# Kernel optimization log

Hardware: AMD Instinct MI355X
Metric: run time of the kernel (lower is better)

Reference implementation:

```python
import jax, jax.numpy as jnp
from jax import lax

D_MODEL = 1024
BATCH = 1
SEQ = 16384
DEPTH = 2
DEC_BATCH = 128
DEC_SEQ = 4
PAST_LEN = 16384

N_MIXERS = 2
N_ATTN_LAYERS = (DEPTH + 1) // 2
N_GLA_LAYERS = DEPTH // 2
HEAD_DIM = 64
N_Q_HEADS = D_MODEL // HEAD_DIM
N_KV_HEADS = 4
GROUP = N_Q_HEADS // N_KV_HEADS
WINDOW = 128
ATTN_BLOCK = 128
GLA_HEADS = 4
GLA_DK = (D_MODEL // 2) // GLA_HEADS
GLA_DV = D_MODEL // GLA_HEADS
GLA_GATE_RANK = 16
GLA_TAU = 16.0
GLA_CHUNK = 64
D_FF = 4 * D_MODEL
ALPHA = (2.0 * DEPTH) ** 0.25
BETA = (8.0 * DEPTH) ** -0.25
LN_EPS = 1e-5


F32 = jnp.float32


def _layernorm(x, g, b):
    xf = x.astype(F32)
    mu = jnp.mean(xf, axis=-1, keepdims=True)
    var = jnp.mean(jnp.square(xf - mu), axis=-1, keepdims=True)
    return ((xf - mu) * lax.rsqrt(var + LN_EPS) * g.astype(F32) + b.astype(F32)).astype(x.dtype)


def _adaln(c, w_mod, b_mod):
    mod = jax.nn.silu(c) @ w_mod + b_mod
    shift, scale, gate = jnp.split(mod, 3, axis=-1)
    return shift[:, None, :], scale[:, None, :], gate[:, None, :]


def _alibi_slopes():
    h = jnp.arange(1, N_Q_HEADS + 1, dtype=F32)
    return jnp.exp2(-8.0 * h / N_Q_HEADS).reshape(N_KV_HEADS, GROUP)


def _attend(q, k, v, qpos, kpos, sinks):
    s = jnp.einsum('bntkgd,bnskd->bnkgts', q, k).astype(F32) * (HEAD_DIM ** -0.5)
    dist = qpos[:, :, None] - kpos[:, None, :]
    valid = (dist >= 0) & (dist <= WINDOW) & (kpos[:, None, :] >= 0)
    slopes = _alibi_slopes()
    s = s - slopes[:, :, None, None] * dist[None, :, None, None].astype(F32)
    s = jnp.where(valid[None, :, None, None], s, -jnp.inf)
    sink = jnp.broadcast_to(sinks.astype(F32).reshape(N_KV_HEADS, GROUP, 1, 1), s.shape[:-1] + (1,))
    p = jax.nn.softmax(jnp.concatenate([s, sink], axis=-1), axis=-1)[..., :-1]
    return jnp.einsum('bnkgts,bnskd->bntkgd', p.astype(v.dtype), v)


def _attn_mixer(h, w_in, w_out, sinks, cache_k, cache_v, pos0):
    B, L, _ = h.shape
    qkv = h @ w_in
    nq, nkv = N_Q_HEADS * HEAD_DIM, N_KV_HEADS * HEAD_DIM
    q, k, v = jnp.split(qkv, [nq, nq + nkv], axis=-1)
    q = q.reshape(B, L, N_KV_HEADS, GROUP, HEAD_DIM)
    k = k.reshape(B, L, N_KV_HEADS, HEAD_DIM)
    v = v.reshape(B, L, N_KV_HEADS, HEAD_DIM)
    if cache_k is None:
        nb = L // ATTN_BLOCK
        qb = q.reshape(B, nb, ATTN_BLOCK, N_KV_HEADS, GROUP, HEAD_DIM)
        kb = k.reshape(B, nb, ATTN_BLOCK, N_KV_HEADS, HEAD_DIM)
        vb = v.reshape(B, nb, ATTN_BLOCK, N_KV_HEADS, HEAD_DIM)
        padw = ((0, 0), (1, 0), (0, 0), (0, 0), (0, 0))
        kk = jnp.concatenate([jnp.pad(kb, padw)[:, :-1], kb], axis=2)
        vv = jnp.concatenate([jnp.pad(vb, padw)[:, :-1], vb], axis=2)
        qpos = pos0 + jnp.arange(L, dtype=jnp.int32).reshape(nb, ATTN_BLOCK)
        kpos = jnp.concatenate([qpos - ATTN_BLOCK, qpos], axis=1)
        o = _attend(qb, kk, vv, qpos, kpos, sinks)
        w = min(WINDOW, L)
        new_k, new_v = k[:, L - w:], v[:, L - w:]
    else:
        W = cache_k.shape[1]
        kk = jnp.concatenate([cache_k.astype(k.dtype), k], axis=1)
        vv = jnp.concatenate([cache_v.astype(v.dtype), v], axis=1)
        qpos = (pos0 + jnp.arange(L, dtype=jnp.int32))[None]
        kpos = (pos0 - W + jnp.arange(W + L, dtype=jnp.int32))[None]
        o = _attend(q[:, None], kk[:, None], vv[:, None], qpos, kpos, sinks)
        new_k, new_v = kk[:, L:], vv[:, L:]
    o = o.reshape(B, L, nq) @ w_out
    return o, new_k, new_v


def _gla_chunked(q, k, v, lg, S0):
    B, L, H, dk = q.shape
    C = min(GLA_CHUNK, L)
    pad = (-L) % C
    n = (L + pad) // C

    def blk(a):
        a = jnp.pad(a.astype(F32), ((0, 0), (0, pad), (0, 0), (0, 0)))
        return a.reshape(B, n, C, H, a.shape[-1])

    q, k, v, lg = blk(q), blk(k), blk(v), blk(lg)
    b = jnp.cumsum(lg, axis=2)
    qd = q * jnp.exp(b)
    kd = k * jnp.exp(-b)
    causal = jnp.tril(jnp.ones((C, C), dtype=bool))
    A = jnp.where(causal, jnp.einsum('bnthk,bnshk->bnhts', qd, kd), 0.0)
    o_intra = jnp.einsum('bnhts,bnshv->bnthv', A, v)
    bC = b[:, :, -1]
    kdec = k * jnp.exp(bC[:, :, None] - b)

    def step(S, inp):
        qd_c, kdec_c, v_c, bC_c = inp
        o_c = jnp.einsum('bthk,bhkv->bthv', qd_c, S)
        S = jnp.exp(bC_c)[..., None] * S + jnp.einsum('bthk,bthv->bhkv', kdec_c, v_c)
        return S, o_c

    S, o_inter = lax.scan(step, S0.astype(F32),
                          (jnp.moveaxis(qd, 1, 0), jnp.moveaxis(kdec, 1, 0),
                           jnp.moveaxis(v, 1, 0), jnp.moveaxis(bC, 1, 0)))
    o = o_intra + jnp.moveaxis(o_inter, 0, 1)
    return o.reshape(B, n * C, H, -1)[:, :L], S


def _gla_mixer(h, w_in, w_gate_up, b_gate, norm_g, w_out, S0):
    B, L, _ = h.shape
    nk, nv = GLA_HEADS * GLA_DK, GLA_HEADS * GLA_DV
    proj = h @ w_in
    q, k, v, r, gdown = jnp.split(proj, [nk, 2 * nk, 2 * nk + nv, 2 * nk + 2 * nv], axis=-1)
    lg = jax.nn.log_sigmoid((gdown @ w_gate_up + b_gate).astype(F32)) / GLA_TAU
    q = q.reshape(B, L, GLA_HEADS, GLA_DK) * (GLA_DK ** -0.5)
    k = k.reshape(B, L, GLA_HEADS, GLA_DK)
    v = v.reshape(B, L, GLA_HEADS, GLA_DV)
    lg = lg.reshape(B, L, GLA_HEADS, GLA_DK)
    if S0 is None:
        S0 = jnp.zeros((B, GLA_HEADS, GLA_DK, GLA_DV), F32)
    o, S = _gla_chunked(q, k, v, lg, S0)
    o = o * lax.rsqrt(jnp.mean(jnp.square(o), axis=-1, keepdims=True) + LN_EPS) * norm_g.astype(F32)
    o = o.reshape(B, L, nv) * jax.nn.silu(r.astype(F32))
    return o.astype(h.dtype) @ w_out, S


def _mlp(h, w1, w2):
    return jnp.square(jax.nn.relu(h @ w1)) @ w2


def _trunk(x, c, caches_k, caches_v, states, pos0, w_mod, b_mod, ln_g, ln_b,
           attn_w_in, attn_w_out, attn_sinks, gla_w_in, gla_w_gate_up, gla_b_gate,
           gla_norm_g, gla_w_out, mlp_w1, mlp_w2):
    new_k, new_v, new_s = [], [], []
    for i in range(DEPTH):
        j = i // N_MIXERS
        shift, scale, gate = _adaln(c, w_mod[i, 0], b_mod[i, 0])
        h = x * (1.0 + scale) + shift
        if i % N_MIXERS == 0:
            ck = None if caches_k is None else caches_k[j]
            cv = None if caches_v is None else caches_v[j]
            out, kn, vn = _attn_mixer(h, attn_w_in[j], attn_w_out[j], attn_sinks[j], ck, cv, pos0)
            new_k.append(kn)
            new_v.append(vn)
        else:
            s0 = None if states is None else states[j]
            out, sn = _gla_mixer(h, gla_w_in[j], gla_w_gate_up[j], gla_b_gate[j],
                                 gla_norm_g[j], gla_w_out[j], s0)
            new_s.append(sn)
        x = _layernorm(ALPHA * x + gate * out, ln_g[i, 0], ln_b[i, 0])
        shift, scale, gate = _adaln(c, w_mod[i, 1], b_mod[i, 1])
        out = _mlp(x * (1.0 + scale) + shift, mlp_w1[i], mlp_w2[i])
        x = _layernorm(ALPHA * x + gate * out, ln_g[i, 1], ln_b[i, 1])
    return x, jnp.stack(new_k), jnp.stack(new_v), jnp.stack(new_s)


def setup_inputs(seed: int = 0) -> dict:
    key = jax.random.key(seed)
    ks = jax.random.split(key, 24)
    nrm = jax.random.normal
    win = min(WINDOW, PAST_LEN)
    nq, nkv = N_Q_HEADS * HEAD_DIM, N_KV_HEADS * HEAD_DIM
    nk, nv = GLA_HEADS * GLA_DK, GLA_HEADS * GLA_DV
    attn_cols = nq + 2 * nkv
    gla_cols = 2 * nk + 2 * nv + GLA_GATE_RANK
    attn_col_scale = jnp.concatenate([jnp.ones((nq + nkv,), F32), jnp.full((nkv,), BETA, F32)])
    gla_col_scale = jnp.concatenate([jnp.ones((2 * nk,), F32), jnp.full((nv,), BETA, F32),
                                     jnp.ones((nv + GLA_GATE_RANK,), F32)])
    return {
        "x_prompt": nrm(ks[0], (BATCH, SEQ, D_MODEL), F32),
        "x_sample": nrm(ks[1], (DEC_BATCH, DEC_SEQ, D_MODEL), F32),
        "cache_k": nrm(ks[2], (N_ATTN_LAYERS, DEC_BATCH, win, N_KV_HEADS, HEAD_DIM), F32),
        "cache_v": nrm(ks[3], (N_ATTN_LAYERS, DEC_BATCH, win, N_KV_HEADS, HEAD_DIM), F32),
        "state_gla": nrm(ks[4], (N_GLA_LAYERS, DEC_BATCH, GLA_HEADS, GLA_DK, GLA_DV), F32),
        "c_prompt": nrm(ks[5], (BATCH, D_MODEL), F32),
        "c_sample": nrm(ks[6], (DEC_BATCH, D_MODEL), F32),
        "w_mod": nrm(ks[7], (DEPTH, 2, D_MODEL, 3 * D_MODEL), F32) * D_MODEL ** -0.5,
        "b_mod": nrm(ks[8], (DEPTH, 2, 3 * D_MODEL), F32) * 0.02,
        "ln_g": 1.0 + 0.02 * nrm(ks[9], (DEPTH, 2, D_MODEL), F32),
        "ln_b": 0.02 * nrm(ks[10], (DEPTH, 2, D_MODEL), F32),
        "attn_w_in": nrm(ks[11], (N_ATTN_LAYERS, D_MODEL, attn_cols), F32) * D_MODEL ** -0.5 * attn_col_scale,
        "attn_w_out": nrm(ks[12], (N_ATTN_LAYERS, nq, D_MODEL), F32) * nq ** -0.5 * BETA,
        "attn_sinks": nrm(ks[13], (N_ATTN_LAYERS, N_Q_HEADS), F32),
        "gla_w_in": nrm(ks[14], (N_GLA_LAYERS, D_MODEL, gla_cols), F32) * D_MODEL ** -0.5 * gla_col_scale,
        "gla_w_gate_up": nrm(ks[15], (N_GLA_LAYERS, GLA_GATE_RANK, nk), F32) * GLA_GATE_RANK ** -0.5,
        "gla_b_gate": 0.1 * nrm(ks[16], (N_GLA_LAYERS, nk), F32),
        "gla_norm_g": 1.0 + 0.02 * nrm(ks[17], (N_GLA_LAYERS, GLA_DV), F32),
        "gla_w_out": nrm(ks[18], (N_GLA_LAYERS, nv, D_MODEL), F32) * nv ** -0.5 * BETA,
        "mlp_w1": nrm(ks[19], (DEPTH, D_MODEL, D_FF), F32) * D_MODEL ** -0.5,
        "mlp_w2": nrm(ks[20], (DEPTH, D_FF, D_MODEL), F32) * D_FF ** -0.5 * BETA,
    }


def reference(x_prompt, x_sample, cache_k, cache_v, state_gla, c_prompt, c_sample,
              w_mod, b_mod, ln_g, ln_b, attn_w_in, attn_w_out, attn_sinks,
              gla_w_in, gla_w_gate_up, gla_b_gate, gla_norm_g, gla_w_out, mlp_w1, mlp_w2):
    y_prompt, k_p, v_p, s_p = _trunk(
        x_prompt, c_prompt, None, None, None, 0, w_mod, b_mod, ln_g, ln_b,
        attn_w_in, attn_w_out, attn_sinks, gla_w_in, gla_w_gate_up, gla_b_gate,
        gla_norm_g, gla_w_out, mlp_w1, mlp_w2)
    y_sample, k_s, v_s, s_s = _trunk(
        x_sample, c_sample, cache_k, cache_v, state_gla, PAST_LEN, w_mod, b_mod, ln_g, ln_b,
        attn_w_in, attn_w_out, attn_sinks, gla_w_in, gla_w_gate_up, gla_b_gate,
        gla_norm_g, gla_w_out, mlp_w1, mlp_w2)
    return (y_prompt, y_sample, k_p, v_p, s_p, k_s, v_s, s_s)
```

## Files before the change

### kernel.hip

```cpp
#include <hip/hip_runtime.h>
#include <hip/hip_cooperative_groups.h>
#include <cstdio>
#include <cstdint>
namespace cg = cooperative_groups;

#define LAS __attribute__((address_space(3)))
typedef unsigned short bf16_t;
typedef short bf16x8 __attribute__((ext_vector_type(8)));
typedef float f32x4 __attribute__((ext_vector_type(4)));
typedef unsigned u32x4 __attribute__((ext_vector_type(4)));
typedef unsigned u32x2 __attribute__((ext_vector_type(2)));

constexpr int D = 1024, LP = 16384, NSEQ = 128, LS = 4, RS = NSEQ * LS, R = LP + RS;
constexpr int CPAD = 256, MODN = 12288;
constexpr int NQKV = 1536, GLAN = 3088, GLANP = 3328, DFF = 4096;
constexpr float ALPHA = 1.4142135623730951f;
constexpr float LN_EPS = 1e-5f;
constexpr int NPH = 19;
constexpr int LDS_BYTES = 131072 + 1024;

constexpr size_t O_Y = 0, O_KP = 17301504, O_VP = 17334272, O_GP = 17367040, O_KS = 17498112, O_VS = 21692416, O_GS = 25886720;
constexpr size_t WS_WT_AIN = 0;
constexpr size_t WS_WT_AOUT = WS_WT_AIN + (size_t)NQKV * D * 2;
constexpr size_t WS_WT_GIN = WS_WT_AOUT + (size_t)D * D * 2;
constexpr size_t WS_WT_GOUT = WS_WT_GIN + (size_t)GLANP * D * 2;
constexpr size_t WS_WT_W1 = WS_WT_GOUT + (size_t)D * D * 2;
constexpr size_t WS_WT_W2 = WS_WT_W1 + (size_t)2 * DFF * D * 2;
constexpr size_t WS_MOD = WS_WT_W2 + (size_t)2 * DFF * D * 2;
constexpr size_t WS_CMAT = WS_MOD + (size_t)CPAD * MODN * 4;
constexpr size_t WS_H = WS_CMAT + (size_t)CPAD * D * 2;
constexpr size_t WS_GST = WS_H + (size_t)R * D * 2;
constexpr size_t WS_PART = WS_GST;
constexpr size_t WS_GDEC = WS_GST + (size_t)64 * 4 * 256 * 128 * 4;
constexpr size_t WS_BIG = WS_GDEC + (size_t)64 * 4 * 128 * 4;
constexpr size_t WS_CTL = WS_BIG + (size_t)R * DFF * 2;
constexpr size_t CTL_BYTES = 16384;
constexpr size_t WS_STATS = WS_CTL + CTL_BYTES;
constexpr size_t WS_END = WS_STATS + (size_t)R * 8;

struct Params {
    const float* in[21];
    float* out;
    unsigned char* ws;
    int ph_lo, ph_hi;
};

typedef __bf16 bf16x2_t __attribute__((ext_vector_type(2)));
typedef float f32x2_t __attribute__((ext_vector_type(2)));
__device__ __forceinline__ unsigned cvt_pk_bf16(float lo, float hi) { const f32x2_t v = {lo, hi}; const bf16x2_t r = __builtin_convertvector(v, bf16x2_t); return __builtin_bit_cast(unsigned, r); }
__device__ __forceinline__ float bf2f(bf16_t b) { return __builtin_bit_cast(float, (unsigned)b << 16); }
__device__ __forceinline__ float bflo(unsigned u) { return __builtin_bit_cast(float, u << 16); }
__device__ __forceinline__ float bfhi(unsigned u) { return __builtin_bit_cast(float, u & 0xffff0000u); }
__device__ __forceinline__ int tidx() { int t = threadIdx.x; asm volatile("" : "+v"(t)); return t; }
// ... 81 lines not shown
        const int row0 = u.pm * BM + wr * 64 + fr, col0 = u.pn * BM + wc * 32 + 8 * fq;
#pragma unroll
        for (int ai = 0; ai < 2; ++ai)
#pragma unroll
            for (int m = 0; m < 4; ++m) { bf16_t* rowp = O + (size_t)(row0 + ai * HALF + m * 16) * ldc + col0;
#pragma unroll
                for (int bj = 0; bj < 2; ++bj) { f32x4 v0 = acc[ai][bj][m][0], v1 = acc[ai][bj][m][1];
                    if (act) {
#pragma unroll
                        for (int e = 0; e < 4; ++e) { float a = fmaxf(v0[e], 0.f), b = fmaxf(v1[e], 0.f); v0[e] = a * a; v1[e] = b * b; } }
                    u32x4 o; o[0] = cvt_pk_bf16(v0[0], v0[1]); o[1] = cvt_pk_bf16(v0[2], v0[3]); o[2] = cvt_pk_bf16(v1[0], v1[1]); o[3] = cvt_pk_bf16(v1[2], v1[3]);
                    *(u32x4*)(rowp + bj * HALF) = o; } }
    }
};
struct EpiResid {
    static constexpr bool PERM = false;
    float* Y; const float* X0; const float* X1; const float* gate; float* part; float* dry; const float* lg; const float* lb; const float* stats;
    __device__ __forceinline__ void operator()(const f32x4 (&acc)[2][2][4][2], const Unit& u, int wr, int wc, int fr, int fq) const {
        const int row0 = u.pm * BM + wr * 64 + fr, col0 = u.pn * BM + wc * 32 + 4 * fq;
        if (u.ks >= 0) {
            float* pb = part + ((size_t)u.ks * RS + (row0 - LP)) * D + col0;
#pragma unroll
            for (int ai = 0; ai < 2; ++ai)
#pragma unroll
                for (int m = 0; m < 4; ++m)
#pragma unroll
                    for (int bj = 0; bj < 2; ++bj)
#pragma unroll
                        for (int n = 0; n < 2; ++n) *(f32x4*)(pb + (size_t)(ai * HALF + m * 16) * D + bj * HALF + n * 16) = acc[ai][bj][m][n];
            return;
        }
#pragma unroll
        for (int bj = 0; bj < 2; ++bj)
#pragma unroll
            for (int n = 0; n < 2; ++n) {
                const int col = col0 + bj * HALF + n * 16;
                const f32x4 g = *(const f32x4*)(gate + col);
                f32x4 lgv = (f32x4){1.f, 1.f, 1.f, 1.f}, lbv = (f32x4){0.f, 0.f, 0.f, 0.f};
                if (lg) { lgv = *(const f32x4*)(lg + col); lbv = *(const f32x4*)(lb + col); }
#pragma unroll
                for (int r8 = 0; r8 < 8; ++r8) {
                    const int row = row0 + (r8 >> 2) * HALF + (r8 & 3) * 16;
                    f32x4 x = *(const f32x4*)(X0 + (size_t)row * D + col);
                    if (lg) { const float2 st = *(const float2*)(stats + 2 * (size_t)row); x = (x - st.x) * st.y * lgv + lbv; }
                    float* yr = dry ? dry + (size_t)(row & 4095) * D : Y + (size_t)row * D;
                    *(f32x4*)(yr + col) = x * ALPHA + g * acc[r8 >> 2][bj][r8 & 3][n]; } }
    }
};

template <class Epi, class Sched>
__device__ __forceinline__ void gemm_phase(LAS unsigned char* lds, const Gemm g, const Sched& S, const Epi& E) {
    const int tid = tidx(), wid = __builtin_amdgcn_readfirstlane(tid >> 6), lane = tid & 63, wr = wid >> 2, wc = wid & 3, fr = lane & 15, fq = lane >> 4;
    const int K = g.K;
    unsigned voffA[2], voffB[2];
#pragma unroll
    for (int i = 0; i < 2; ++i) { int Rr, C; stage_rc(tid * 16 + i * 8192, Rr, C); const int Rb = Epi::PERM ? ((Rr & ~31) + perm32(Rr & 31)) : Rr;
        voffA[i] = (unsigned)(Rr * K + C) * 2u; voffB[i] = (unsigned)(Rb * K + C) * 2u; }
    const size_t kstep = (size_t)(BK * 2);
    const size_t hstep = (size_t)HALF * K * 2;
    const size_t tstep = 2 * hstep;
    const unsigned ldsw = (unsigned)wid * 1024u;
// ... 146 lines not shown
#pragma unroll 2
    for (int row = wg * 8 + wave; row < R; row += nwg * 8) {
        const float* xr = row < LP ? p.in[0] + (size_t)row * D : p.in[1] + (size_t)(row - LP) * D;
        const float* mr = mod + (size_t)crow_of(row) * MODN;
#pragma unroll
        for (int k = 0; k < 4; ++k) { const int col = k * 256 + lane * 4;
            const f32x4 x = *(const f32x4*)(xr + col);
            f32x4 sh = sh0[k], sc = sc0[k];
            if (row >= LP) { sh = *(const f32x4*)(mr + col); sc = *(const f32x4*)(mr + 1024 + col) + 1.f; }
            const f32x4 h = x * sc + sh;
            u32x2 o; o[0] = cvt_pk_bf16(h[0], h[1]); o[1] = cvt_pk_bf16(h[2], h[3]);
            *(u32x2*)(H + (size_t)row * D + col) = o; }
    }
}

__device__ __forceinline__ void phase_ln(const Params& p, int lnidx, int nset, int nsplit, int gset, int wg, int nwg, bool dry = false) {
    const int tid = tidx(), lane = tid & 63, wave = tid >> 6;
    const float* mod = (const float*)(p.ws + WS_MOD);
    bf16_t* H = (bf16_t*)(p.ws + WS_H);
    float* stats = (float*)(p.ws + WS_STATS);
    float* Y = p.out;
    const float* g = p.in[9] + lnidx * D; const float* b = p.in[10] + lnidx * D;
    f32x4 gv[4], bv[4];
#pragma unroll
    for (int k = 0; k < 4; ++k) { gv[k] = *(const f32x4*)(g + k * 256 + lane * 4); bv[k] = *(const f32x4*)(b + k * 256 + lane * 4); }
    f32x4 gm[4], bm[4];
#pragma unroll
    for (int k = 0; k < 4; ++k) { gm[k] = gv[k]; bm[k] = bv[k];
        if (nset >= 0) { const f32x4 sh = *(const f32x4*)(mod + nset * 3072 + k * 256 + lane * 4), sc = *(const f32x4*)(mod + nset * 3072 + 1024 + k * 256 + lane * 4) + 1.f;
            gm[k] = gv[k] * sc; bm[k] = bv[k] * sc + sh; } }
    const int rstep = nwg * 8;
    f32x4 nv[4];
    { const int row0 = wg * 8 + wave;
#pragma unroll
      for (int k = 0; k < 4; ++k) nv[k] = *(const f32x4*)(Y + (size_t)row0 * D + k * 256 + lane * 4); }
    for (int row = wg * 8 + wave; row < R; row += rstep) {
        float* yr = Y + (size_t)row * D;
        f32x4 v[4]; float s = 0.f;
        if (row < LP) {
#pragma unroll
            for (int k = 0; k < 4; ++k) v[k] = nv[k];
            if (row + rstep < LP) {
#pragma unroll
                for (int k = 0; k < 4; ++k) nv[k] = *(const f32x4*)(yr + (size_t)rstep * D + k * 256 + lane * 4); }
        } else {
            const float* pr = (const float*)(p.ws + WS_PART) + (size_t)(row - LP) * D;
            const float* gr = mod + (size_t)crow_of(row) * MODN + gset * 3072 + 2048;
            float mu0 = 0.f, rs0 = 1.f;
            if (lnidx > 0) { const float2 st = *(const float2*)(stats + 2 * (size_t)row); mu0 = st.x; rs0 = st.y; }
#pragma unroll
            for (int k = 0; k < 4; ++k) { const int col = k * 256 + lane * 4;
                f32x4 a = *(const f32x4*)(pr + col);
                for (int sp = 1; sp < nsplit; ++sp) a = a + *(const f32x4*)(pr + (size_t)sp * RS * D + col);
                f32x4 x;
                if (lnidx == 0) x = *(const f32x4*)(p.in[1] + (size_t)(row - LP) * D + col);
                else x = (*(const f32x4*)(yr + col) - mu0) * rs0 * *(const f32x4*)(g - D + col) + *(const f32x4*)(b - D + col);
                v[k] = x * ALPHA + *(const f32x4*)(gr + col) * a;
                if (nset >= 0 && !dry) *(f32x4*)(yr + col) = v[k]; }
        }
#pragma unroll
        for (int k = 0; k < 4; ++k) s += v[k][0] + v[k][1] + v[k][2] + v[k][3];
        const float mu = wave_sum(s) * (1.f / D);
        float q = 0.f;
#pragma unroll
        for (int k = 0; k < 4; ++k) { const f32x4 d = v[k] - mu; q += d[0] * d[0] + d[1] * d[1] + d[2] * d[2] + d[3] * d[3]; }
        const float rstd = rsqrtf(wave_sum(q) * (1.f / D) + LN_EPS);
        if (nset >= 0 && lane == 0 && !dry) *(float2*)(stats + 2 * (size_t)row) = make_float2(mu, rstd);
        const float* mr = mod + (size_t)crow_of(row) * MODN + (nset >= 0 ? nset * 3072 : 0);
#pragma unroll
        for (int k = 0; k < 4; ++k) { const int col = k * 256 + lane * 4;
            const f32x4 x = (v[k] - mu) * rstd * gv[k] + bv[k];
            if (nset < 0) *(f32x4*)(yr + col) = x;
            else {
                f32x4 h;
                if (row < LP) h = (v[k] - mu) * rstd * gm[k] + bm[k];
                else { const f32x4 sh = *(const f32x4*)(mr + col), sc = *(const f32x4*)(mr + 1024 + col); h = x * (sc + 1.f) + sh; }
                u32x2 o; o[0] = cvt_pk_bf16(h[0], h[1]); o[1] = cvt_pk_bf16(h[2], h[3]);
                *(u32x2*)((dry ? (bf16_t*)(p.ws + WS_BIG + (size_t)80 * 1024 * 1024) : H) + (size_t)row * D + col) = o; } }
    }
}

__device__ __forceinline__ void attn_prompt_unit(const Params& p, unsigned char* shm, int unit) {
    const int tid = tidx(), lane = tid & 63, w = tid >> 6, c = lane & 15, q = lane >> 4;
    const int nb = unit >> 2, hk = unit & 3;
    const bf16_t* QKV = (const bf16_t*)(p.ws + WS_BIG);
    bf16_t* O = (bf16_t*)(p.ws + WS_H);
    bf16_t* Ks = (bf16_t*)shm;
    bf16_t* Vs = (bf16_t*)(shm + 36864);
    const int rbase = nb * 128 - 128;
#pragma unroll
    for (int i = 0; i < 4; ++i) { const int ch = tid + i * 512, s = ch >> 3, cc = ch & 7; const int grow = rbase + s;
        u32x4 v = (u32x4){0u, 0u, 0u, 0u};
        if (grow >= 0) v = *(const u32x4*)(QKV + (size_t)grow * NQKV + 1024 + hk * 64 + cc * 8);
        *(u32x4*)(Ks + s * 72 + cc * 8) = v; }
#pragma unroll
    for (int i = 0; i < 4; ++i) { const int ch = tid + i * 512, sr = ch >> 3, cc = ch & 7; const int grow = rbase + sr;
        u32x4 v = (u32x4){0u, 0u, 0u, 0u};
        if (grow >= 0) v = *(const u32x4*)(QKV + (size_t)grow * NQKV + 1280 + hk * 64 + cc * 8);
        *(u32x4*)(Vs + sr * 72 + cc * 8) = v; }
    if (nb == 127) {
        float* ok = p.out + O_KP; float* ov = p.out + O_VP;
        for (int idx = tid; idx < 128 * 64; idx += 512) { const int s = idx >> 6, d = idx & 63; const size_t row = (size_t)(LP - 128 + s);
            ok[(s * 4 + hk) * 64 + d] = bf2f(QKV[row * NQKV + 1024 + hk * 64 + d]);
            ov[(s * 4 + hk) * 64 + d] = bf2f(QKV[row * NQKV + 1280 + hk * 64 + d]); }
    }
    __syncthreads();
#pragma unroll 1
    for (int it = 0; it < 4; ++it) {
        const int task = w + 8 * (it >> 1), tt = it & 1;
        const int hq = hk * 4 + (task >> 2), w0 = (task & 3) * 32;
        const float slope = exp2f(-0.5f * (float)(hq + 1));
        const float sink = p.in[13][hq];
        bf16x8 qf[2];
#pragma unroll
        for (int kk = 0; kk < 2; ++kk) qf[kk] = *(const bf16x8*)(QKV + (size_t)(nb * 128 + w0 + tt * 16 + c) * NQKV + hq * 64 + kk * 32 + q * 8);
        f32x4 sc[10];
#pragma unroll
        for (int st = 0; st < 10; ++st) {
            sc[st] = (f32x4){0.f, 0.f, 0.f, 0.f};
#pragma unroll
            for (int kk = 0; kk < 2; ++kk) {
                const bf16x8 kf = *(const bf16x8*)(Ks + (w0 + st * 16 + c) * 72 + kk * 32 + q * 8);
                sc[st] = __builtin_amdgcn_mfma_f32_16x16x32_bf16(kf, qf[kk], sc[st], 0, 0, 0);
            }
        }
        float mx = sink;
        const int tq = w0 + tt * 16 + c;
#pragma unroll
        for (int st = 0; st < 10; ++st)
#pragma unroll
// ... 35 lines not shown
    }
    __syncthreads();
}

__device__ __forceinline__ void attn_sample_unit(const Params& p, unsigned char* shm, int unit) {
    const int tid = tidx(), lane = tid & 63, w = tid >> 6;
    const int b = unit >> 2, hk = unit & 3;
    const bf16_t* QKV = (const bf16_t*)(p.ws + WS_BIG);
    bf16_t* O = (bf16_t*)(p.ws + WS_H);
    float* Kf = (float*)shm;
    float* Vf = Kf + 132 * 65;
    float* Qf = Vf + 132 * 65;
    float* P = Qf + 16 * 64;
    const float* ck = p.in[2]; const float* cv = p.in[3];
    float* ok = p.out + O_KS; float* ov = p.out + O_VS;
    for (int idx = tid; idx < 128 * 64; idx += 512) { const int j = idx >> 6, d = idx & 63;
        const size_t src = ((size_t)(b * 128 + j) * 4 + hk) * 64 + d;
        const float kv = ck[src], vv = cv[src];
        Kf[j * 65 + d] = kv; Vf[j * 65 + d] = vv;
        if (j >= 4) { const size_t dst = ((size_t)(b * 128 + j - 4) * 4 + hk) * 64 + d; ok[dst] = kv; ov[dst] = vv; } }
    if (tid < 256) { const int t = tid >> 6, d = tid & 63; const size_t row = (size_t)(LP + b * 4 + t);
        const float kv = bf2f(QKV[row * NQKV + 1024 + hk * 64 + d]), vv = bf2f(QKV[row * NQKV + 1280 + hk * 64 + d]);
        Kf[(128 + t) * 65 + d] = kv; Vf[(128 + t) * 65 + d] = vv;
        const size_t dst = ((size_t)(b * 128 + 124 + t) * 4 + hk) * 64 + d; ok[dst] = kv; ov[dst] = vv; }
    for (int idx = tid; idx < 16 * 64; idx += 512) { const int row = idx >> 6, d = idx & 63, g = row >> 2, t = row & 3;
        Qf[idx] = bf2f(QKV[(size_t)(LP + b * 4 + t) * NQKV + (hk * 4 + g) * 64 + d]); }
    __syncthreads();
    for (int idx = tid; idx < 16 * 132; idx += 512) { const int row = idx / 132, j = idx - row * 132, g = row >> 2, t = row & 3;
        const int dist = t + 128 - j;
        float v = -INFINITY;
        if (dist >= 0 && dist <= 128) {
            float a = 0.f;
#pragma unroll 16
            for (int d = 0; d < 64; ++d) a += Qf[row * 64 + d] * Kf[j * 65 + d];
            v = a * 0.125f - exp2f(-0.5f * (float)(hk * 4 + g + 1)) * (float)dist; }
// ... 110 lines not shown
    }
    float* dst = GST + (size_t)(sc * 4 + h) * 256 * 128;
#pragma unroll
    for (int ib = 0; ib < 8; ++ib)
#pragma unroll
        for (int jb = 0; jb < 2; ++jb) *(f32x4*)(dst + (size_t)(w * 32 + jb * 16 + c) * 128 + ib * 16 + q * 4) = S[ib][jb];
    if (tid < 128) GDEC[(sc * 4 + h) * 128 + tid] = dec;
}

__device__ __forceinline__ void gla_g2(const Params& p, int wg, int nwg) {
    float* GST = (float*)(p.ws + WS_GST); const float* GDEC = (const float*)(p.ws + WS_GDEC);
    float* og = p.out + O_GP;
    for (int idx = wg * 512 + tidx(); idx < 4 * 256 * 128; idx += nwg * 512) {
        const int h = idx >> 15, j = (idx >> 7) & 255, i = idx & 127;
        float S = 0.f;
        for (int s0 = 0; s0 < 64; s0 += 8) {
            float d[8], a[8];
#pragma unroll
            for (int k = 0; k < 8; ++k) { d[k] = GST[((size_t)((s0 + k) * 4 + h) * 256 + j) * 128 + i]; a[k] = GDEC[((s0 + k) * 4 + h) * 128 + i]; }
#pragma unroll
            for (int k = 0; k < 8; ++k) { GST[((size_t)((s0 + k) * 4 + h) * 256 + j) * 128 + i] = S; S = __expf(a[k]) * S + d[k]; }
        }
        og[(h * 128 + i) * 256 + j] = S;
    }
}

__device__ __forceinline__ void gla_g3_item(const Params& p, unsigned char* shm, int item) {
    const int tid = tidx(), lane = tid & 63, w = tid >> 6, c = lane & 15, q = lane >> 4;
    const int sc = item >> 2, h = item & 3;
    const bf16_t* PROJ = (const bf16_t*)(p.ws + WS_BIG);
    bf16_t* O = (bf16_t*)(p.ws + WS_H);
    const float* GST = (const float*)(p.ws + WS_GST);
    const bf16_t* QD = (const bf16_t*)(shm + G_QD); const bf16_t* KD = (const bf16_t*)(shm + G_KD); const bf16_t* VT = (const bf16_t*)(shm + G_VT);
    bf16_t* AM = (bf16_t*)(shm + G_AM); float* RED = (float*)(shm + G_RED);
    float wup[16]; const int i = tid & 127;
#pragma unroll
// ... 73 lines not shown
                const u32x2 ru = *(const u32x2*)(PROJ + row * GLANP + 2048 + h * 256 + j);
                const f32x4 ng = jb ? ng1 : ng0;
                const float v0 = o[jb][tb][0] * rs * ng[0] * siluf(bflo(ru[0])), v1 = o[jb][tb][1] * rs * ng[1] * siluf(bfhi(ru[0]));
                const float v2 = o[jb][tb][2] * rs * ng[2] * siluf(bflo(ru[1])), v3 = o[jb][tb][3] * rs * ng[3] * siluf(bfhi(ru[1]));
                u32x2 u; u[0] = cvt_pk_bf16(v0, v1); u[1] = cvt_pk_bf16(v2, v3);
                *(u32x2*)(O + row * D + h * 256 + j) = u; } }
        __syncthreads();
    }
}

__device__ __forceinline__ void gla_sample_item(const Params& p, unsigned char* shm, int item) {
    const int tid = tidx(), lane = tid & 63, w = tid >> 6;
    const int b = item >> 2, h = item & 3;
    const bf16_t* PROJ = (const bf16_t*)(p.ws + WS_BIG);
    bf16_t* O = (bf16_t*)(p.ws + WS_H);
    float* A_ = (float*)shm; float* Q_ = A_ + 512; float* K_ = Q_ + 512; float* V_ = K_ + 512; float* OP = V_ + 1024; float* RED = OP + 2048;
    { const int i = tid & 127, t = tid >> 7; const size_t row = (size_t)(LP + b * 4 + t);
      float z = p.in[16][h * 128 + i];
#pragma unroll
      for (int j = 0; j < 16; ++j) z += bf2f(PROJ[row * GLANP + 3072 + j]) * p.in[15][j * 512 + h * 128 + i];
      A_[t * 128 + i] = __expf(log_sigmoid(z) * (1.f / 16.f));
      Q_[t * 128 + i] = bf2f(PROJ[row * GLANP + h * 128 + i]) * 0.08838834764831845f;
      K_[t * 128 + i] = bf2f(PROJ[row * GLANP + 512 + h * 128 + i]); }
#pragma unroll
    for (int e = 0; e < 2; ++e) { const int idx = tid + e * 512, t = idx >> 8, j = idx & 255; V_[idx] = bf2f(PROJ[(size_t)(LP + b * 4 + t) * GLANP + 1024 + h * 256 + j]); }
    __syncthreads();
    const int j = tid & 255, half = tid >> 8;
    const float v0 = V_[j], v1 = V_[256 + j], v2 = V_[512 + j], v3 = V_[768 + j];
    float o0 = 0.f, o1 = 0.f, o2 = 0.f, o3 = 0.f;
    const float* sin_ = p.in[4] + (size_t)(b * 4 + h) * 128 * 256; float* sout = p.out + O_GS + (size_t)(b * 4 + h) * 128 * 256;
#pragma unroll 8
    for (int ii = 0; ii < 64; ++ii) { const int i = half * 64 + ii;
        float S = sin_[i * 256 + j];
        S = A_[i] * S + K_[i] * v0; o0 += Q_[i] * S;
        S = A_[128 + i] * S + K_[128 + i] * v1; o1 += Q_[128 + i] * S;
        S = A_[256 + i] * S + K_[256 + i] * v2; o2 += Q_[256 + i] * S;
        S = A_[384 + i] * S + K_[384 + i] * v3; o3 += Q_[384 + i] * S;
        sout[i * 256 + j] = S; }
    OP[(half * 4 + 0) * 256 + j] = o0; OP[(half * 4 + 1) * 256 + j] = o1; OP[(half * 4 + 2) * 256 + j] = o2; OP[(half * 4 + 3) * 256 + j] = o3;
    __syncthreads();
    const int t0 = half * 2;
    const float a0 = OP[t0 * 256 + j] + OP[(4 + t0) * 256 + j], a1 = OP[(t0 + 1) * 256 + j] + OP[(4 + t0 + 1) * 256 + j];
    const float s0 = wave_sum(a0 * a0), s1 = wave_sum(a1 * a1);
    if (lane == 0) { RED[w * 2] = s0; RED[w * 2 + 1] = s1; }
    __syncthreads();
    const int wb = half * 4;
    const float q0 = RED[wb * 2] + RED[(wb + 1) * 2] + RED[(wb + 2) * 2] + RED[(wb + 3) * 2];
    const float q1 = RED[wb * 2 + 1] + RED[(wb + 1) * 2 + 1] + RED[(wb + 2) * 2 + 1] + RED[(wb + 3) * 2 + 1];
    const float ng = p.in[17][j];
    { const size_t row = (size_t)(LP + b * 4 + t0);
      const float r0v = bf2f(PROJ[row * GLANP + 2048 + h * 256 + j]), r1v = bf2f(PROJ[(row + 1) * GLANP + 2048 + h * 256 + j]);
      O[row * D + h * 256 + j] = (bf16_t)(cvt_pk_bf16(a0 * rsqrtf(q0 * (1.f / 256.f) + LN_EPS) * ng * siluf(r0v), 0.f) & 0xffffu);
      O[(row + 1) * D + h * 256 + j] = (bf16_t)(cvt_pk_bf16(a1 * rsqrtf(q1 * (1.f / 256.f) + LN_EPS) * ng * siluf(r1v), 0.f) & 0xffffu); }
    __syncthreads();
}

#define XB_TMO      128
// ... 117 lines not shown
                pg8::EpiBf16 E{BIG, N, 0}; pg8::gemm_phase(lds, g, S, E); }
        PH(0) if (l == 0 && wg >= 140) phase_prep(p, shm, wg - 140, nwg - 140, 2);
        GSYNC();
        if (l == 0) {
            PH(4) for (int u = wg; u < 512 + 512; u += nwg) { if (u < 512) attn_prompt_unit(p, shm, u); else attn_sample_unit(p, shm, u - 512); }
            GSYNC();
        } else {
            PH(11) for (int u = wg; u < 256; u += nwg) gla_g1_item(p, shm, u);
            GSYNC();
            PH(12) { gla_g2(p, wg, nwg); for (int u = wg; u < 512; u += nwg) gla_sample_item(p, shm, u); }
            GSYNC();
            PH(13) for (int u = wg; u < 256; u += nwg) gla_g3_item(p, shm, u);
            GSYNC();
        }
        PH(5) { pg8::Gemm g{Hb, (const bf16_t*)(ws + (l ? WS_WT_GOUT : WS_WT_AOUT)), R, D, D, 256}; pg8::SplitOrder S; S.init(D, 4, nwg, wg);
                pg8::EpiResid E{p.out, l ? p.out : p.in[0], l ? p.out + (size_t)LP * D : p.in[1], MOD + (2 * l) * 3072 + 2048, (float*)(ws + WS_PART), nullptr,
                                l ? p.in[9] + 1 * D : nullptr, l ? p.in[10] + 1 * D : nullptr, (const float*)(ws + WS_STATS)}; pg8::gemm_phase(lds, g, S, E); }
        GSYNC();
        PH(6) phase_ln(p, 2 * l, 2 * l + 1, 4, 2 * l, wg, nwg);
        GSYNC();
        PH(7) { pg8::Gemm g{Hb, (const bf16_t*)(ws + WS_WT_W1) + (size_t)l * DFF * D, R, DFF, D, D}; pg8::StaticOrder S; S.init(R, DFF, nwg, wg);
                pg8::EpiBf16 E{BIG, DFF, 1}; pg8::gemm_phase(lds, g, S, E); }
        GSYNC();
        PH(8) { pg8::Gemm g{BIG, (const bf16_t*)(ws + WS_WT_W2) + (size_t)l * D * DFF, R, D, DFF, 256}; pg8::SplitOrder S; S.init(D, 16, nwg, wg);
                pg8::EpiResid E{p.out, p.out, p.out + (size_t)LP * D, MOD + (l * 2 + 1) * 3072 + 2048, (float*)(ws + WS_PART), nullptr, p.in[9] + (l * 2) * D, p.in[10] + (l * 2) * D, (const float*)(ws + WS_STATS)}; pg8::gemm_phase(lds, g, S, E); }
        GSYNC();
        PH(9) phase_ln(p, 2 * l + 1, l ? -1 : 2, 16, 2 * l + 1, wg, nwg);
        if (l == 0) GSYNC();
    }
}

#ifndef MK_ONE_LAUNCH
#define MK_ONE_LAUNCH 1
#endif

extern "C" void kernel_launch(void* const* d_in, const int* in_sizes, int n_in, void* d_out, int out_size, void* d_ws, size_t ws_size, hipStream_t stream) {
    static int grid = 0;
    if (grid == 0) {
        if (n_in != 21 || ws_size < WS_END) { fprintf(stderr, "kernel_launch: unexpected n_in %d or ws_size %zu (< %zu)\n", n_in, ws_size, (size_t)WS_END); grid = -1; return; }
        int dev = 0, cus = 0, per_cu = 0;
// ... 25 lines not shown
```

Before: 1.504 ms.

## Store residual pre-norm activations in bf16 and restructure GLA and attention inner loops

The residual GEMM epilogue now writes pre-LayerNorm activations for prompt rows as bf16 into a new workspace buffer, with a permuted column layout, instead of fp32 into the output. LayerNorm reads that bf16 buffer with 8-wide vector loads, which roughly halves the traffic of the memory-bound residual/LN phases but lowers the precision of the residual stream. The change also bundles several unrelated tweaks: prefetching Q fragments in prompt attention, vectorised float4 copies of the KV cache in sample attention, a wider unroll of the GLA chunk-state scan, and a register-blocked rewrite of the GLA sample-state update.

```diff
diff --git a/kernel.hip b/kernel.hip
--- a/kernel.hip
+++ b/kernel.hip
@@ -36,7 +36,8 @@
 constexpr size_t WS_CTL = WS_BIG + (size_t)R * DFF * 2;
 constexpr size_t CTL_BYTES = 16384;
 constexpr size_t WS_STATS = WS_CTL + CTL_BYTES;
-constexpr size_t WS_END = WS_STATS + (size_t)R * 8;
+constexpr size_t WS_YB = WS_STATS + (size_t)R * 8;
+constexpr size_t WS_END = WS_YB + (size_t)R * D * 2;
 
 struct Params {
     const float* in[21];
@@ -148,10 +149,10 @@
     }
 };
 struct EpiResid {
-    static constexpr bool PERM = false;
-    float* Y; const float* X0; const float* X1; const float* gate; float* part; float* dry; const float* lg; const float* lb; const float* stats;
+    static constexpr bool PERM = true;
+    bf16_t* Yb; const float* Xin; const float* gate; float* part; const float* lg; const float* lb; const float* stats;
     __device__ __forceinline__ void operator()(const f32x4 (&acc)[2][2][4][2], const Unit& u, int wr, int wc, int fr, int fq) const {
-        const int row0 = u.pm * BM + wr * 64 + fr, col0 = u.pn * BM + wc * 32 + 4 * fq;
+        const int row0 = u.pm * BM + wr * 64 + fr, col0 = u.pn * BM + wc * 32 + 8 * fq;
         if (u.ks >= 0) {
             float* pb = part + ((size_t)u.ks * RS + (row0 - LP)) * D + col0;
 #pragma unroll
@@ -159,26 +160,28 @@
 #pragma unroll
                 for (int m = 0; m < 4; ++m)
 #pragma unroll
-                    for (int bj = 0; bj < 2; ++bj)
-#pragma unroll
-                        for (int n = 0; n < 2; ++n) *(f32x4*)(pb + (size_t)(ai * HALF + m * 16) * D + bj * HALF + n * 16) = acc[ai][bj][m][n];
+                    for (int bj = 0; bj < 2; ++bj) { float* q = pb + (size_t)(ai * HALF + m * 16) * D + bj * HALF;
+                        *(f32x4*)q = acc[ai][bj][m][0]; *(f32x4*)(q + 4) = acc[ai][bj][m][1]; }
             return;
         }
 #pragma unroll
-        for (int bj = 0; bj < 2; ++bj)
-#pragma unroll
-            for (int n = 0; n < 2; ++n) {
-                const int col = col0 + bj * HALF + n * 16;
-                const f32x4 g = *(const f32x4*)(gate + col);
-                f32x4 lgv = (f32x4){1.f, 1.f, 1.f, 1.f}, lbv = (f32x4){0.f, 0.f, 0.f, 0.f};
-                if (lg) { lgv = *(const f32x4*)(lg + col); lbv = *(const f32x4*)(lb + col); }
-#pragma unroll
-                for (int r8 = 0; r8 < 8; ++r8) {
-                    const int row = row0 + (r8 >> 2) * HALF + (r8 & 3) * 16;
-                    f32x4 x = *(const f32x4*)(X0 + (size_t)row * D + col);
-                    if (lg) { const float2 st = *(const float2*)(stats + 2 * (size_t)row); x = (x - st.x) * st.y * lgv + lbv; }
-                    float* yr = dry ? dry + (size_t)(row & 4095) * D : Y + (size_t)row * D;
-                    *(f32x4*)(yr + col) = x * ALPHA + g * acc[r8 >> 2][bj][r8 & 3][n]; } }
+        for (int bj = 0; bj < 2; ++bj) {
+            const int col = col0 + bj * HALF;
+            const f32x4 g0 = *(const f32x4*)(gate + col), g1 = *(const f32x4*)(gate + col + 4);
+            f32x4 l0 = (f32x4){1.f, 1.f, 1.f, 1.f}, l1 = l0, b0 = (f32x4){0.f, 0.f, 0.f, 0.f}, b1 = b0;
+            if (!Xin) { l0 = *(const f32x4*)(lg + col); l1 = *(const f32x4*)(lg + col + 4); b0 = *(const f32x4*)(lb + col); b1 = *(const f32x4*)(lb + col + 4); }
+#pragma unroll
+            for (int r8 = 0; r8 < 8; ++r8) {
+                const int row = row0 + (r8 >> 2) * HALF + (r8 & 3) * 16;
+                bf16_t* yp = Yb + (size_t)row * D + col;
+                f32x4 x0, x1;
+                if (Xin) { x0 = *(const f32x4*)(Xin + (size_t)row * D + col); x1 = *(const f32x4*)(Xin + (size_t)row * D + col + 4); }
+                else { const u32x4 yb = *(const u32x4*)yp; const float2 st = *(const float2*)(stats + 2 * (size_t)row);
+                    x0 = (f32x4){bflo(yb[0]), bfhi(yb[0]), bflo(yb[1]), bfhi(yb[1])}; x1 = (f32x4){bflo(yb[2]), bfhi(yb[2]), bflo(yb[3]), bfhi(yb[3])};
+                    x0 = (x0 - st.x) * st.y * l0 + b0; x1 = (x1 - st.x) * st.y * l1 + b1; }
+                const f32x4 y0 = x0 * ALPHA + g0 * acc[r8 >> 2][bj][r8 & 3][0], y1 = x1 * ALPHA + g1 * acc[r8 >> 2][bj][r8 & 3][1];
+                u32x4 o; o[0] = cvt_pk_bf16(y0[0], y0[1]); o[1] = cvt_pk_bf16(y0[2], y0[3]); o[2] = cvt_pk_bf16(y1[0], y1[1]); o[3] = cvt_pk_bf16(y1[2], y1[3]);
+                *(u32x4*)yp = o; } }
     }
 };
 
@@ -355,49 +358,50 @@
     }
 }
 
-__device__ __forceinline__ void phase_ln(const Params& p, int lnidx, int nset, int nsplit, int gset, int wg, int nwg, bool dry = false) {
+__device__ __forceinline__ void phase_ln(const Params& p, int lnidx, int nset, int nsplit, int gset, int wg, int nwg) {
     const int tid = tidx(), lane = tid & 63, wave = tid >> 6;
     const float* mod = (const float*)(p.ws + WS_MOD);
     bf16_t* H = (bf16_t*)(p.ws + WS_H);
+    const bf16_t* Yb = (const bf16_t*)(p.ws + WS_YB);
     float* stats = (float*)(p.ws + WS_STATS);
     float* Y = p.out;
     const float* g = p.in[9] + lnidx * D; const float* b = p.in[10] + lnidx * D;
+#define COLK(k) ((((k) >> 1) * 512) + lane * 8 + ((k) & 1) * 4)
     f32x4 gv[4], bv[4];
 #pragma unroll
-    for (int k = 0; k < 4; ++k) { gv[k] = *(const f32x4*)(g + k * 256 + lane * 4); bv[k] = *(const f32x4*)(b + k * 256 + lane * 4); }
+    for (int k = 0; k < 4; ++k) { gv[k] = *(const f32x4*)(g + COLK(k)); bv[k] = *(const f32x4*)(b + COLK(k)); }
     f32x4 gm[4], bm[4];
 #pragma unroll
     for (int k = 0; k < 4; ++k) { gm[k] = gv[k]; bm[k] = bv[k];
-        if (nset >= 0) { const f32x4 sh = *(const f32x4*)(mod + nset * 3072 + k * 256 + lane * 4), sc = *(const f32x4*)(mod + nset * 3072 + 1024 + k * 256 + lane * 4) + 1.f;
+        if (nset >= 0) { const f32x4 sh = *(const f32x4*)(mod + nset * 3072 + COLK(k)), sc = *(const f32x4*)(mod + nset * 3072 + 1024 + COLK(k)) + 1.f;
             gm[k] = gv[k] * sc; bm[k] = bv[k] * sc + sh; } }
     const int rstep = nwg * 8;
-    f32x4 nv[4];
+    u32x4 nv[2];
     { const int row0 = wg * 8 + wave;
-#pragma unroll
-      for (int k = 0; k < 4; ++k) nv[k] = *(const f32x4*)(Y + (size_t)row0 * D + k * 256 + lane * 4); }
+      nv[0] = *(const u32x4*)(Yb + (size_t)row0 * D + lane * 8); nv[1] = *(const u32x4*)(Yb + (size_t)row0 * D + 512 + lane * 8); }
     for (int row = wg * 8 + wave; row < R; row += rstep) {
         float* yr = Y + (size_t)row * D;
         f32x4 v[4]; float s = 0.f;
         if (row < LP) {
 #pragma unroll
-            for (int k = 0; k < 4; ++k) v[k] = nv[k];
-            if (row + rstep < LP) {
-#pragma unroll
-                for (int k = 0; k < 4; ++k) nv[k] = *(const f32x4*)(yr + (size_t)rstep * D + k * 256 + lane * 4); }
+            for (int k2 = 0; k2 < 2; ++k2) { v[2 * k2] = (f32x4){bflo(nv[k2][0]), bfhi(nv[k2][0]), bflo(nv[k2][1]), bfhi(nv[k2][1])};
+                v[2 * k2 + 1] = (f32x4){bflo(nv[k2][2]), bfhi(nv[k2][2]), bflo(nv[k2][3]), bfhi(nv[k2][3])}; }
+            if (row + rstep < LP) { nv[0] = *(const u32x4*)(Yb + (size_t)(row + rstep) * D + lane * 8); nv[1] = *(const u32x4*)(Yb + (size_t)(row + rstep) * D + 512 + lane * 8); }
         } else {
             const float* pr = (const float*)(p.ws + WS_PART) + (size_t)(row - LP) * D;
             const float* gr = mod + (size_t)crow_of(row) * MODN + gset * 3072 + 2048;
             float mu0 = 0.f, rs0 = 1.f;
             if (lnidx > 0) { const float2 st = *(const float2*)(stats + 2 * (size_t)row); mu0 = st.x; rs0 = st.y; }
 #pragma unroll
-            for (int k = 0; k < 4; ++k) { const int col = k * 256 + lane * 4;
+            for (int k = 0; k < 4; ++k) { const int col = COLK(k);
                 f32x4 a = *(const f32x4*)(pr + col);
+#pragma unroll 3
                 for (int sp = 1; sp < nsplit; ++sp) a = a + *(const f32x4*)(pr + (size_t)sp * RS * D + col);
                 f32x4 x;
                 if (lnidx == 0) x = *(const f32x4*)(p.in[1] + (size_t)(row - LP) * D + col);
                 else x = (*(const f32x4*)(yr + col) - mu0) * rs0 * *(const f32x4*)(g - D + col) + *(const f32x4*)(b - D + col);
                 v[k] = x * ALPHA + *(const f32x4*)(gr + col) * a;
-                if (nset >= 0 && !dry) *(f32x4*)(yr + col) = v[k]; }
+                if (nset >= 0) *(f32x4*)(yr + col) = v[k]; }
         }
 #pragma unroll
         for (int k = 0; k < 4; ++k) s += v[k][0] + v[k][1] + v[k][2] + v[k][3];
@@ -406,19 +410,24 @@
 #pragma unroll
         for (int k = 0; k < 4; ++k) { const f32x4 d = v[k] - mu; q += d[0] * d[0] + d[1] * d[1] + d[2] * d[2] + d[3] * d[3]; }
         const float rstd = rsqrtf(wave_sum(q) * (1.f / D) + LN_EPS);
-        if (nset >= 0 && lane == 0 && !dry) *(float2*)(stats + 2 * (size_t)row) = make_float2(mu, rstd);
+        if (nset >= 0 && lane == 0) *(float2*)(stats + 2 * (size_t)row) = make_float2(mu, rstd);
         const float* mr = mod + (size_t)crow_of(row) * MODN + (nset >= 0 ? nset * 3072 : 0);
-#pragma unroll
-        for (int k = 0; k < 4; ++k) { const int col = k * 256 + lane * 4;
-            const f32x4 x = (v[k] - mu) * rstd * gv[k] + bv[k];
-            if (nset < 0) *(f32x4*)(yr + col) = x;
-            else {
-                f32x4 h;
-                if (row < LP) h = (v[k] - mu) * rstd * gm[k] + bm[k];
-                else { const f32x4 sh = *(const f32x4*)(mr + col), sc = *(const f32x4*)(mr + 1024 + col); h = x * (sc + 1.f) + sh; }
-                u32x2 o; o[0] = cvt_pk_bf16(h[0], h[1]); o[1] = cvt_pk_bf16(h[2], h[3]);
-                *(u32x2*)((dry ? (bf16_t*)(p.ws + WS_BIG + (size_t)80 * 1024 * 1024) : H) + (size_t)row * D + col) = o; } }
-    }
+        if (nset < 0) {
+#pragma unroll
+            for (int k = 0; k < 4; ++k) *(f32x4*)(yr + COLK(k)) = (v[k] - mu) * rstd * gv[k] + bv[k];
+        } else {
+            f32x4 h[4];
+#pragma unroll
+            for (int k = 0; k < 4; ++k) { const int col = COLK(k);
+                if (row < LP) h[k] = (v[k] - mu) * rstd * gm[k] + bm[k];
+                else { const f32x4 x = (v[k] - mu) * rstd * gv[k] + bv[k]; const f32x4 sh = *(const f32x4*)(mr + col), sc = *(const f32x4*)(mr + 1024 + col); h[k] = x * (sc + 1.f) + sh; } }
+#pragma unroll
+            for (int k2 = 0; k2 < 2; ++k2) { u32x4 o; o[0] = cvt_pk_bf16(h[2 * k2][0], h[2 * k2][1]); o[1] = cvt_pk_bf16(h[2 * k2][2], h[2 * k2][3]);
+                o[2] = cvt_pk_bf16(h[2 * k2 + 1][0], h[2 * k2 + 1][1]); o[3] = cvt_pk_bf16(h[2 * k2 + 1][2], h[2 * k2 + 1][3]);
+                *(u32x4*)(H + (size_t)row * D + k2 * 512 + lane * 8) = o; }
+        }
+    }
+#undef COLK
 }
 
 __device__ __forceinline__ void attn_prompt_unit(const Params& p, unsigned char* shm, int unit) {
@@ -446,6 +455,9 @@
             ov[(s * 4 + hk) * 64 + d] = bf2f(QKV[row * NQKV + 1280 + hk * 64 + d]); }
     }
     __syncthreads();
+    bf16x8 qn[2];
+#pragma unroll
+    for (int kk = 0; kk < 2; ++kk) qn[kk] = *(const bf16x8*)(QKV + (size_t)(nb * 128 + (w & 3) * 32 + c) * NQKV + (hk * 4 + (w >> 2)) * 64 + kk * 32 + q * 8);
 #pragma unroll 1
     for (int it = 0; it < 4; ++it) {
         const int task = w + 8 * (it >> 1), tt = it & 1;
@@ -454,7 +466,10 @@
         const float sink = p.in[13][hq];
         bf16x8 qf[2];
 #pragma unroll
-        for (int kk = 0; kk < 2; ++kk) qf[kk] = *(const bf16x8*)(QKV + (size_t)(nb * 128 + w0 + tt * 16 + c) * NQKV + hq * 64 + kk * 32 + q * 8);
+        for (int kk = 0; kk < 2; ++kk) qf[kk] = qn[kk];
+        { const int it2 = it < 3 ? it + 1 : 3, task2 = w + 8 * (it2 >> 1), tt2 = it2 & 1, hq2 = hk * 4 + (task2 >> 2), w02 = (task2 & 3) * 32;
+#pragma unroll
+          for (int kk = 0; kk < 2; ++kk) qn[kk] = *(const bf16x8*)(QKV + (size_t)(nb * 128 + w02 + tt2 * 16 + c) * NQKV + hq2 * 64 + kk * 32 + q * 8); }
         f32x4 sc[10];
 #pragma unroll
         for (int st = 0; st < 10; ++st) {
@@ -520,11 +535,15 @@
     float* P = Qf + 16 * 64;
     const float* ck = p.in[2]; const float* cv = p.in[3];
     float* ok = p.out + O_KS; float* ov = p.out + O_VS;
-    for (int idx = tid; idx < 128 * 64; idx += 512) { const int j = idx >> 6, d = idx & 63;
-        const size_t src = ((size_t)(b * 128 + j) * 4 + hk) * 64 + d;
-        const float kv = ck[src], vv = cv[src];
-        Kf[j * 65 + d] = kv; Vf[j * 65 + d] = vv;
-        if (j >= 4) { const size_t dst = ((size_t)(b * 128 + j - 4) * 4 + hk) * 64 + d; ok[dst] = kv; ov[dst] = vv; } }
+    { f32x4 kq[4], vq[4];
+#pragma unroll
+      for (int e = 0; e < 4; ++e) { const int ch = tid + e * 512, j = ch >> 4, c4 = (ch & 15) * 4; const size_t src = ((size_t)(b * 128 + j) * 4 + hk) * 64 + c4;
+          kq[e] = *(const f32x4*)(ck + src); vq[e] = *(const f32x4*)(cv + src); }
+#pragma unroll
+      for (int e = 0; e < 4; ++e) { const int ch = tid + e * 512, j = ch >> 4, c4 = (ch & 15) * 4;
+#pragma unroll
+          for (int x = 0; x < 4; ++x) { Kf[j * 65 + c4 + x] = kq[e][x]; Vf[j * 65 + c4 + x] = vq[e][x]; }
+          if (j >= 4) { const size_t dst = ((size_t)(b * 128 + j - 4) * 4 + hk) * 64 + c4; *(f32x4*)(ok + dst) = kq[e]; *(f32x4*)(ov + dst) = vq[e]; } } }
     if (tid < 256) { const int t = tid >> 6, d = tid & 63; const size_t row = (size_t)(LP + b * 4 + t);
         const float kv = bf2f(QKV[row * NQKV + 1024 + hk * 64 + d]), vv = bf2f(QKV[row * NQKV + 1280 + hk * 64 + d]);
         Kf[(128 + t) * 65 + d] = kv; Vf[(128 + t) * 65 + d] = vv;
@@ -665,12 +684,12 @@
     for (int idx = wg * 512 + tidx(); idx < 4 * 256 * 128; idx += nwg * 512) {
         const int h = idx >> 15, j = (idx >> 7) & 255, i = idx & 127;
         float S = 0.f;
-        for (int s0 = 0; s0 < 64; s0 += 8) {
-            float d[8], a[8];
-#pragma unroll
-            for (int k = 0; k < 8; ++k) { d[k] = GST[((size_t)((s0 + k) * 4 + h) * 256 + j) * 128 + i]; a[k] = GDEC[((s0 + k) * 4 + h) * 128 + i]; }
-#pragma unroll
-            for (int k = 0; k < 8; ++k) { GST[((size_t)((s0 + k) * 4 + h) * 256 + j) * 128 + i] = S; S = __expf(a[k]) * S + d[k]; }
+        for (int s0 = 0; s0 < 64; s0 += 32) {
+            float d[32], a[32];
+#pragma unroll
+            for (int k = 0; k < 32; ++k) { d[k] = GST[((size_t)((s0 + k) * 4 + h) * 256 + j) * 128 + i]; a[k] = GDEC[((s0 + k) * 4 + h) * 128 + i]; }
+#pragma unroll
+            for (int k = 0; k < 32; ++k) { GST[((size_t)((s0 + k) * 4 + h) * 256 + j) * 128 + i] = S; S = __expf(a[k]) * S + d[k]; }
         }
         og[(h * 128 + i) * 256 + j] = S;
     }
@@ -774,7 +793,7 @@
     const int b = item >> 2, h = item & 3;
     const bf16_t* PROJ = (const bf16_t*)(p.ws + WS_BIG);
     bf16_t* O = (bf16_t*)(p.ws + WS_H);
-    float* A_ = (float*)shm; float* Q_ = A_ + 512; float* K_ = Q_ + 512; float* V_ = K_ + 512; float* OP = V_ + 1024; float* RED = OP + 2048;
+    float* A_ = (float*)shm; float* Q_ = A_ + 512; float* K_ = Q_ + 512; float* V_ = K_ + 512; float* OP = V_ + 1024; float* RED = OP + 8192;
     { const int i = tid & 127, t = tid >> 7; const size_t row = (size_t)(LP + b * 4 + t);
       float z = p.in[16][h * 128 + i];
 #pragma unroll
@@ -785,22 +804,29 @@
 #pragma unroll
     for (int e = 0; e < 2; ++e) { const int idx = tid + e * 512, t = idx >> 8, j = idx & 255; V_[idx] = bf2f(PROJ[(size_t)(LP + b * 4 + t) * GLANP + 1024 + h * 256 + j]); }
     __syncthreads();
+    const float* sin_ = p.in[4] + (size_t)(b * 4 + h) * 128 * 256; float* sout = p.out + O_GS + (size_t)(b * 4 + h) * 128 * 256;
+    {
+      const int jq = tid & 63, ig = tid >> 6;
+      f32x4 vv[4], oo[4];
+#pragma unroll
+      for (int t = 0; t < 4; ++t) { vv[t] = *(const f32x4*)(V_ + t * 256 + 4 * jq); oo[t] = (f32x4){0.f, 0.f, 0.f, 0.f}; }
+      const float* sp = sin_ + (size_t)(ig * 16) * 256 + 4 * jq; float* so = sout + (size_t)(ig * 16) * 256 + 4 * jq;
+      f32x4 S[16];
+#pragma unroll
+      for (int ii = 0; ii < 16; ++ii) S[ii] = *(const f32x4*)(sp + ii * 256);
+#pragma unroll
+      for (int ii = 0; ii < 16; ++ii) { const int i = ig * 16 + ii;
+#pragma unroll
+          for (int t = 0; t < 4; ++t) { S[ii] = S[ii] * A_[t * 128 + i] + vv[t] * K_[t * 128 + i]; oo[t] = oo[t] + S[ii] * Q_[t * 128 + i]; }
+          *(f32x4*)(so + ii * 256) = S[ii]; }
+#pragma unroll
+      for (int t = 0; t < 4; ++t) *(f32x4*)(OP + (ig * 4 + t) * 256 + 4 * jq) = oo[t]; }
+    __syncthreads();
     const int j = tid & 255, half = tid >> 8;
-    const float v0 = V_[j], v1 = V_[256 + j], v2 = V_[512 + j], v3 = V_[768 + j];
-    float o0 = 0.f, o1 = 0.f, o2 = 0.f, o3 = 0.f;
-    const float* sin_ = p.in[4] + (size_t)(b * 4 + h) * 128 * 256; float* sout = p.out + O_GS + (size_t)(b * 4 + h) * 128 * 256;
-#pragma unroll 8
-    for (int ii = 0; ii < 64; ++ii) { const int i = half * 64 + ii;
-        float S = sin_[i * 256 + j];
-        S = A_[i] * S + K_[i] * v0; o0 += Q_[i] * S;
-        S = A_[128 + i] * S + K_[128 + i] * v1; o1 += Q_[128 + i] * S;
-        S = A_[256 + i] * S + K_[256 + i] * v2; o2 += Q_[256 + i] * S;
-        S = A_[384 + i] * S + K_[384 + i] * v3; o3 += Q_[384 + i] * S;
-        sout[i * 256 + j] = S; }
-    OP[(half * 4 + 0) * 256 + j] = o0; OP[(half * 4 + 1) * 256 + j] = o1; OP[(half * 4 + 2) * 256 + j] = o2; OP[(half * 4 + 3) * 256 + j] = o3;
-    __syncthreads();
     const int t0 = half * 2;
-    const float a0 = OP[t0 * 256 + j] + OP[(4 + t0) * 256 + j], a1 = OP[(t0 + 1) * 256 + j] + OP[(4 + t0 + 1) * 256 + j];
+    float a0 = 0.f, a1 = 0.f;
+#pragma unroll
+    for (int g8 = 0; g8 < 8; ++g8) { a0 += OP[(g8 * 4 + t0) * 256 + j]; a1 += OP[(g8 * 4 + t0 + 1) * 256 + j]; }
     const float s0 = wave_sum(a0 * a0), s1 = wave_sum(a1 * a1);
     if (lane == 0) { RED[w * 2] = s0; RED[w * 2 + 1] = s1; }
     __syncthreads();
@@ -948,8 +974,7 @@
             GSYNC();
         }
         PH(5) { pg8::Gemm g{Hb, (const bf16_t*)(ws + (l ? WS_WT_GOUT : WS_WT_AOUT)), R, D, D, 256}; pg8::SplitOrder S; S.init(D, 4, nwg, wg);
-                pg8::EpiResid E{p.out, l ? p.out : p.in[0], l ? p.out + (size_t)LP * D : p.in[1], MOD + (2 * l) * 3072 + 2048, (float*)(ws + WS_PART), nullptr,
-                                l ? p.in[9] + 1 * D : nullptr, l ? p.in[10] + 1 * D : nullptr, (const float*)(ws + WS_STATS)}; pg8::gemm_phase(lds, g, S, E); }
+                pg8::EpiResid E{(bf16_t*)(ws + WS_YB), l ? nullptr : p.in[0], MOD + (2 * l) * 3072 + 2048, (float*)(ws + WS_PART), p.in[9] + 1 * D, p.in[10] + 1 * D, (const float*)(ws + WS_STATS)}; pg8::gemm_phase(lds, g, S, E); }
         GSYNC();
         PH(6) phase_ln(p, 2 * l, 2 * l + 1, 4, 2 * l, wg, nwg);
         GSYNC();
@@ -957,7 +982,7 @@
                 pg8::EpiBf16 E{BIG, DFF, 1}; pg8::gemm_phase(lds, g, S, E); }
         GSYNC();
         PH(8) { pg8::Gemm g{BIG, (const bf16_t*)(ws + WS_WT_W2) + (size_t)l * D * DFF, R, D, DFF, 256}; pg8::SplitOrder S; S.init(D, 16, nwg, wg);
-                pg8::EpiResid E{p.out, p.out, p.out + (size_t)LP * D, MOD + (l * 2 + 1) * 3072 + 2048, (float*)(ws + WS_PART), nullptr, p.in[9] + (l * 2) * D, p.in[10] + (l * 2) * D, (const float*)(ws + WS_STATS)}; pg8::gemm_phase(lds, g, S, E); }
+                pg8::EpiResid E{(bf16_t*)(ws + WS_YB), nullptr, MOD + (l * 2 + 1) * 3072 + 2048, (float*)(ws + WS_PART), p.in[9] + (l * 2) * D, p.in[10] + (l * 2) * D, (const float*)(ws + WS_STATS)}; pg8::gemm_phase(lds, g, S, E); }
         GSYNC();
         PH(9) phase_ln(p, 2 * l + 1, l ? -1 : 2, 16, 2 * l + 1, wg, nwg);
         if (l == 0) GSYNC();
```

Result: faster. 1.344 ms (-10.6%).
